# Kernel optimization log

Measured on AMD Instinct MI355X. Metric: run time of the kernel, lower is better.

The kernel has to match this reference:

```python
import jax, jax.numpy as jnp
from jax import lax

D_MODEL = 1024
BATCH = 8
SEQ = 2048
DEPTH = 2
DEC_BATCH = 128
DEC_SEQ = 4
PAST_LEN = 16384

N_MIXERS = 2
N_RET_LAYERS = (DEPTH + 1) // 2
N_SWA_LAYERS = DEPTH // 2
RET_HEADS = 4
RET_DK = 256
RET_DV = 512
RET_CHUNK = 128
SWA_Q_HEADS = 16
SWA_KV_HEADS = 4
SWA_GROUP = SWA_Q_HEADS // SWA_KV_HEADS
SWA_HEAD_DIM = 64
WINDOW = 128
SWA_BLOCK = 128
ROPE_THETA = 10000.0
D_FF = -(-8 * D_MODEL // (3 * 256)) * 256
EPS = 1e-6


F32 = jnp.float32


def rms_norm(x, gain=None):
    xf = x.astype(F32)
    y = xf * lax.rsqrt(jnp.mean(xf * xf, axis=-1, keepdims=True) + EPS)
    if gain is not None:
        y = y * gain.astype(F32)
    return y.astype(x.dtype)


def rope(x, pos, inv_freq):
    ang = pos[:, None] * inv_freq[None, :]
    cos = jnp.cos(ang)[:, None, :]
    sin = jnp.sin(ang)[:, None, :]
    xf = x.astype(F32)
    half = xf.shape[-1] // 2
    x1, x2 = xf[..., :half], xf[..., half:]
    return jnp.concatenate([x1 * cos - x2 * sin, x2 * cos + x1 * sin], axis=-1).astype(x.dtype)


def ret_inv_freq():
    return 1.0 / (ROPE_THETA ** jnp.linspace(0.0, 1.0, RET_DK // 2, dtype=F32))


def swa_inv_freq():
    return 1.0 / (ROPE_THETA ** (jnp.arange(0, SWA_HEAD_DIM, 2, dtype=F32) / SWA_HEAD_DIM))


def ret_log_decay():
    return jnp.log(1.0 - 2.0 ** (-5.0 - jnp.arange(RET_HEADS, dtype=F32)))


def retention_chunk(S, q, k, v, lg):
    C = q.shape[1]
    idx = jnp.arange(C, dtype=F32)
    diff = idx[:, None] - idx[None, :]
    decay = jnp.where(diff >= 0, jnp.exp(jnp.maximum(diff, 0.0)[None] * lg[:, None, None]), 0.0)
    scores = jnp.einsum('bihd,bjhd->bhij', q, k) * decay
    o = jnp.einsum('bhij,bjhe->bihe', scores, v)
    q_dec = q * jnp.exp((idx + 1.0)[:, None] * lg[None, :])[None, :, :, None]
    o = o + jnp.einsum('bihd,bhde->bihe', q_dec, S)
    k_dec = k * jnp.exp((C - 1.0 - idx)[:, None] * lg[None, :])[None, :, :, None]
    S_new = jnp.exp(C * lg)[None, :, None, None] * S + jnp.einsum('bjhd,bjhe->bhde', k_dec, v)
    return S_new, o


def retention_mixer(h, S0, w_in, w_out, pos0):
    B, T, _ = h.shape
    hk, hv = RET_HEADS * RET_DK, RET_HEADS * RET_DV
    proj = h @ w_in
    q = proj[..., :hk].reshape(B, T, RET_HEADS, RET_DK)
    k = proj[..., hk:2 * hk].reshape(B, T, RET_HEADS, RET_DK)
    v = proj[..., 2 * hk:2 * hk + hv].reshape(B, T, RET_HEADS, RET_DV)
    g = proj[..., 2 * hk + hv:]
    pos = pos0 + jnp.arange(T, dtype=F32)
    inv = ret_inv_freq()
    q = rope(q, pos, inv).astype(F32)
    k = rope(k, pos, inv).astype(F32) * (RET_DK ** -0.5)
    v = v.astype(F32)
    lg = ret_log_decay()
    C = RET_CHUNK if T % RET_CHUNK == 0 else T
    nc = T // C
    to_chunks = lambda a: jnp.moveaxis(a.reshape(B, nc, C, *a.shape[2:]), 1, 0)

    def step(S, xs):
        qc, kc, vc = xs
        return retention_chunk(S, qc, kc, vc, lg)

    S_fin, o = lax.scan(step, S0.astype(F32), (to_chunks(q), to_chunks(k), to_chunks(v)))
    o = jnp.moveaxis(o, 0, 1).reshape(B, T, RET_HEADS, RET_DV)
    o = rms_norm(o).reshape(B, T, hv)
    y = (jax.nn.silu(g.astype(F32)) * o).astype(h.dtype) @ w_out
    return y, S_fin


def swa_qkv(h, w_in, q_gain, k_gain, pos):
    B, T, _ = h.shape
    nq, nk = SWA_Q_HEADS * SWA_HEAD_DIM, SWA_KV_HEADS * SWA_HEAD_DIM
    proj = h @ w_in
    q = proj[..., :nq].reshape(B, T, SWA_Q_HEADS, SWA_HEAD_DIM)
    k = proj[..., nq:nq + nk].reshape(B, T, SWA_KV_HEADS, SWA_HEAD_DIM)
    v = proj[..., nq + nk:].reshape(B, T, SWA_KV_HEADS, SWA_HEAD_DIM)
    inv = swa_inv_freq()
    q = rope(rms_norm(q, q_gain), pos, inv)
    k = rope(rms_norm(k, k_gain), pos, inv)
    return q, k, v


def sink_attention(q, k, v, mask, sinks):
    s = jnp.einsum('bnqhgd,bnkhd->bnhgqk', q, k).astype(F32) * (SWA_HEAD_DIM ** -0.5)
    s = jnp.where(mask[None, :, None, None], s, -jnp.inf)
    sink = jnp.broadcast_to(sinks.astype(F32).reshape(SWA_KV_HEADS, SWA_GROUP)[None, None, :, :, None, None],
                            s.shape[:-1] + (1,))
    p = jax.nn.softmax(jnp.concatenate([s, sink], axis=-1), axis=-1)[..., :-1]
    return jnp.einsum('bnhgqk,bnkhd->bnqhgd', p.astype(v.dtype), v)


def swa_prompt(h, w_in, w_out, q_gain, k_gain, sinks):
    B, T, _ = h.shape
    q, k, v = swa_qkv(h, w_in, q_gain, k_gain, jnp.arange(T, dtype=F32))
    nb = T // SWA_BLOCK
    qb = q.reshape(B, nb, SWA_BLOCK, SWA_KV_HEADS, SWA_GROUP, SWA_HEAD_DIM)
    kb = k.reshape(B, nb, SWA_BLOCK, SWA_KV_HEADS, SWA_HEAD_DIM)
    vb = v.reshape(B, nb, SWA_BLOCK, SWA_KV_HEADS, SWA_HEAD_DIM)
    band = lambda a: jnp.concatenate([jnp.concatenate([jnp.zeros_like(a[:, :1]), a[:, :-1]], axis=1), a], axis=2)
    kband, vband = band(kb), band(vb)
    i = jnp.arange(SWA_BLOCK)[:, None]
    j = jnp.arange(2 * SWA_BLOCK)[None, :]
    d = SWA_BLOCK + i - j
    n = jnp.arange(nb)[:, None, None]
    mask = (d >= 0) & (d <= WINDOW) & ((n > 0) | (j >= SWA_BLOCK))
    o = sink_attention(qb, kband, vband, mask, sinks).reshape(B, T, SWA_Q_HEADS * SWA_HEAD_DIM)
    L = min(WINDOW, T)
    return o @ w_out, k[:, T - L:], v[:, T - L:]


def swa_sample(h, cache_k, cache_v, w_in, w_out, q_gain, k_gain, sinks):
    B, T, _ = h.shape
    q, k, v = swa_qkv(h, w_in, q_gain, k_gain, PAST_LEN + jnp.arange(T, dtype=F32))
    L = cache_k.shape[1]
    kall = jnp.concatenate([cache_k.astype(k.dtype), k], axis=1)
    vall = jnp.concatenate([cache_v.astype(v.dtype), v], axis=1)
    i = jnp.arange(T)[:, None]
    j = jnp.arange(L + T)[None, :]
    d = i - j + L
    mask = ((d >= 0) & (d <= WINDOW))[None]
    qb = q.reshape(B, 1, T, SWA_KV_HEADS, SWA_GROUP, SWA_HEAD_DIM)
    o = sink_attention(qb, kall[:, None], vall[:, None], mask, sinks).reshape(B, T, SWA_Q_HEADS * SWA_HEAD_DIM)
    return o @ w_out, kall[:, T:], vall[:, T:]


def swiglu(h, w_in, w_out):
    gu = h @ w_in
    g, u = gu[..., :D_FF], gu[..., D_FF:]
    return (jax.nn.silu(g.astype(F32)) * u.astype(F32)).astype(h.dtype) @ w_out


def setup_inputs(seed: int = 0) -> dict:
    key = jax.random.key(seed)
    ks = jax.random.split(key, 16)
    nrm = lambda k, shape, scale: jax.random.normal(k, shape, F32) * scale
    ret_in_w = 2 * RET_HEADS * RET_DK + 2 * RET_HEADS * RET_DV
    swa_in_w = (SWA_Q_HEADS + 2 * SWA_KV_HEADS) * SWA_HEAD_DIM
    buf = min(WINDOW, PAST_LEN)
    return {
        "x_prompt": nrm(ks[0], (BATCH, SEQ, D_MODEL), 1.0),
        "x_sample": nrm(ks[1], (DEC_BATCH, DEC_SEQ, D_MODEL), 1.0),
        "state_ret": nrm(ks[2], (N_RET_LAYERS, DEC_BATCH, RET_HEADS, RET_DK, RET_DV), 0.3),
        "cache_swa_k": nrm(ks[3], (N_SWA_LAYERS, DEC_BATCH, buf, SWA_KV_HEADS, SWA_HEAD_DIM), 1.0),
        "cache_swa_v": nrm(ks[4], (N_SWA_LAYERS, DEC_BATCH, buf, SWA_KV_HEADS, SWA_HEAD_DIM), 1.0),
        "norm_mix": 1.0 + nrm(ks[5], (DEPTH, D_MODEL), 0.02),
        "norm_ffn": 1.0 + nrm(ks[6], (DEPTH, D_MODEL), 0.02),
        "w_ret_in": nrm(ks[7], (N_RET_LAYERS, D_MODEL, ret_in_w), D_MODEL ** -0.5),
        "w_ret_out": nrm(ks[8], (N_RET_LAYERS, RET_HEADS * RET_DV, D_MODEL), (RET_HEADS * RET_DV) ** -0.5),
        "w_swa_in": nrm(ks[9], (N_SWA_LAYERS, D_MODEL, swa_in_w), D_MODEL ** -0.5),
        "w_swa_out": nrm(ks[10], (N_SWA_LAYERS, SWA_Q_HEADS * SWA_HEAD_DIM, D_MODEL), (SWA_Q_HEADS * SWA_HEAD_DIM) ** -0.5),
        "swa_q_norm": 1.0 + nrm(ks[11], (N_SWA_LAYERS, SWA_HEAD_DIM), 0.02),
        "swa_k_norm": 1.0 + nrm(ks[12], (N_SWA_LAYERS, SWA_HEAD_DIM), 0.02),
        "swa_sinks": nrm(ks[13], (N_SWA_LAYERS, SWA_Q_HEADS), 1.0),
        "w_ffn_in": nrm(ks[14], (DEPTH, D_MODEL, 2 * D_FF), D_MODEL ** -0.5),
        "w_ffn_out": nrm(ks[15], (DEPTH, D_FF, D_MODEL), D_FF ** -0.5),
    }


def reference(x_prompt, x_sample, state_ret, cache_swa_k, cache_swa_v, norm_mix, norm_ffn,
              w_ret_in, w_ret_out, w_swa_in, w_swa_out, swa_q_norm, swa_k_norm, swa_sinks,
              w_ffn_in, w_ffn_out):
    xp, xs = x_prompt, x_sample
    ret_p, ret_s, kp, vp, ksn, vsn = [], [], [], [], [], []
    for layer in range(DEPTH):
        hp = rms_norm(xp, norm_mix[layer])
        hs = rms_norm(xs, norm_mix[layer])
        if layer % N_MIXERS == 0:
            r = layer // N_MIXERS
            S0 = jnp.zeros((xp.shape[0], RET_HEADS, RET_DK, RET_DV), F32)
            yp, Sp = retention_mixer(hp, S0, w_ret_in[r], w_ret_out[r], 0.0)
            ys, Ss = retention_mixer(hs, state_ret[r], w_ret_in[r], w_ret_out[r], float(PAST_LEN))
            ret_p.append(Sp)
            ret_s.append(Ss)
        else:
            a = layer // N_MIXERS
            yp, k_p, v_p = swa_prompt(hp, w_swa_in[a], w_swa_out[a], swa_q_norm[a], swa_k_norm[a], swa_sinks[a])
            ys, k_s, v_s = swa_sample(hs, cache_swa_k[a], cache_swa_v[a], w_swa_in[a], w_swa_out[a],
                                      swa_q_norm[a], swa_k_norm[a], swa_sinks[a])
            kp.append(k_p)
            vp.append(v_p)
            ksn.append(k_s)
            vsn.append(v_s)
        xp = xp + yp
        xs = xs + ys
        xp = xp + swiglu(rms_norm(xp, norm_ffn[layer]), w_ffn_in[layer], w_ffn_out[layer])
        xs = xs + swiglu(rms_norm(xs, norm_ffn[layer]), w_ffn_in[layer], w_ffn_out[layer])
    new_state_ret_p = jnp.stack(ret_p, 0)
    new_state_ret_s = jnp.stack(ret_s, 0)
    new_cache_swa_k_p = jnp.stack(kp, 0)
    new_cache_swa_v_p = jnp.stack(vp, 0)
    new_cache_swa_k_s = jnp.stack(ksn, 0)
    new_cache_swa_v_s = jnp.stack(vsn, 0)
    return (xp, xs, new_state_ret_p, new_state_ret_s, new_cache_swa_k_p, new_cache_swa_v_p, new_cache_swa_k_s, new_cache_swa_v_s)
```

## Files before the change

kernel.hip:

```cpp
#include <hip/hip_runtime.h>
#include <hip/hip_cooperative_groups.h>
#include <cstdio>
#include <cstdint>
#include <cmath>
#include <cstring>
namespace cg = cooperative_groups;
namespace pg8 {
#define PG8_LAS __attribute__((address_space(3)))
typedef unsigned short bf16_t;
typedef short bf16x8 __attribute__((ext_vector_type(8)));
typedef float f32x4 __attribute__((ext_vector_type(4)));
typedef unsigned u32x4 __attribute__((ext_vector_type(4)));
constexpr int BM = 256, BK = 64, HALF = 128, HTB = HALF * BK * 2  , STAGE_BYTES = 8 * HTB, NXCD = 8, WGM = 8;

__host__ __device__ __forceinline__ int lds_byte(int r, int c) { const int st = (r >> 4) * 2 + (c >> 5), rr = r & 15, cc = c & 31, ob = rr * 64 + cc * 2; return st * 1024 + (ob ^ (((ob >> 9) & 1) << 5)); }
__host__ __device__ __forceinline__ void stage_rc(int b, int& R, int& C) { const int st = b / 1024, sb = b % 1024, swz = sb ^ (((sb >> 9) & 1) << 5); R = (st >> 1) * 16 + swz / 64; C = (st & 1) * 32 + (swz % 64) / 2; }
__host__ __device__ __forceinline__ int perm32(int rho) { const int n = rho >> 4, i = rho & 15; return 8 * (i >> 2) + 4 * n + (i & 3); }

struct Unit { int pm, pn; };
struct Gemm { const bf16_t* A; const bf16_t* Bt; int M, N, K; };

struct StaticOrder {
    int nM, nN, nwg, G, c;
    __host__ __device__ void init(int M, int N, int G_, int c_) { nM = M / BM; nN = N / BM; nwg = nM * nN; G = G_; c = c_; }
// ... 208 lines not shown
            PG8_LDA(At, 1, 1); PG8_STAGE(PG8_SB(1, 0), b3, voffB); PG8_STAGE(PG8_SB(1, 1), b3 + hstep, voffB); PG8_STAGE(PG8_SA(1, 0), a3, voffA);
            PG8_WAIT_V(8); PG8_WAIT_L(0); PG8_BAR; PG8_MMA(1, 0, At, B0); PG8_MMA(1, 1, At, B1); PG8_BAR; PG8_SCHED;
            } else {
            PG8_LDB(B0, 0, 0); PG8_SCHED; PG8_LDA(At, 0, 0); PG8_STAGE(PG8_SA(1, 1), a1 + hstep, voffA);
            PG8_WAIT_L(8); PG8_BAR; PG8_WAIT_L(0); PG8_MMA(0, 0, At, B0); PG8_BAR; PG8_SCHED;
            PG8_LDB(B1, 0, 1); PG8_STAGE(PG8_SB(0, 0), b2, voffB);
            PG8_BAR; PG8_WAIT_L(0); PG8_MMA(0, 1, At, B1); PG8_BAR;
            PG8_LDA(At, 0, 1); PG8_STAGE(PG8_SA(0, 0), a2, voffA);
            PG8_BAR; PG8_WAIT_L(0); PG8_MMA(1, 0, At, B0); PG8_BAR; PG8_SCHED;
            PG8_STAGE(PG8_SB(0, 1), b2 + hstep, voffB);
            PG8_WAIT_V(6); PG8_BAR; PG8_MMA(1, 1, At, B1); PG8_BAR;
            PG8_LDB(B0, 1, 0); PG8_SCHED; PG8_LDA(At, 1, 0); PG8_STAGE(PG8_SA(0, 1), a2 + hstep, voffA);
            PG8_WAIT_L(8); PG8_BAR; PG8_WAIT_L(0); PG8_MMA(0, 0, At, B0); PG8_BAR; PG8_SCHED;
            PG8_LDB(B1, 1, 1); PG8_STAGE(PG8_SB(1, 0), b3, voffB);
            PG8_BAR; PG8_WAIT_L(0); PG8_MMA(0, 1, At, B1); PG8_BAR;
            PG8_LDA(At, 1, 1); PG8_STAGE(PG8_SA(1, 0), a3, voffA);
            PG8_BAR; PG8_WAIT_L(0); PG8_MMA(1, 0, At, B0); PG8_BAR; PG8_SCHED;
            PG8_STAGE(PG8_SB(1, 1), b3 + hstep, voffB);
            PG8_WAIT_V(6); PG8_BAR; PG8_MMA(1, 1, At, B1); PG8_BAR;
            }
        }
        if constexpr (ALIGN_EPI) { if (wr == 0) PG8_BAR; }
        if constexpr (!Epi::AFTER_DRAIN) { E(acc, cur, wr, wc, fr, fq); S.done(cur); }
        if (!has_next) break;
#pragma unroll
        for (int a = 0; a < 2; ++a)
#pragma unroll
            for (int b = 0; b < 2; ++b)
#pragma unroll
                for (int m = 0; m < 4; ++m)
#pragma unroll
                    for (int n = 0; n < 2; ++n) acc[a][b][m][n] = (f32x4){0.f, 0.f, 0.f, 0.f};
        cur = nxt; cA = nA; cB = nB; ++ui;
        if constexpr (ALIGN_EPI) { if (wr == 1) PG8_BAR; }
    }
    PG8_WAIT_V(0);
    if constexpr (!ALIGN_EPI) { if (wr == 0) PG8_BAR; }
    PG8_BAR;
    if constexpr (Epi::AFTER_DRAIN) { E.fused(acc, cur, wr, wc, fr, fq, lds, wid, lane); S.done(cur); }
#undef PG8_SA
#undef PG8_SB
#undef PG8_STAGE
#undef PG8_LDA
#undef PG8_LDB
#undef PG8_MMA
#undef PG8_WAIT_V
#undef PG8_WAIT_L
#undef PG8_BAR
#undef PG8_SCHED
}
}
#define LAS __attribute__((address_space(3)))
typedef unsigned short bf16;
typedef unsigned u32x4 __attribute__((ext_vector_type(4)));
typedef unsigned u32x2 __attribute__((ext_vector_type(2)));
typedef float f32x4 __attribute__((ext_vector_type(4)));
typedef short bf16x8 __attribute__((ext_vector_type(8)));
#define LDS_WAIT() asm volatile("s_waitcnt lgkmcnt(0)" ::: "memory")

constexpr int NWAVES = 8, NTHR = 512;
constexpr int DM = 1024, NP = 16384, NS = 512, MT = NP + NS, SEQ = 2048, DFF = 2816;
constexpr float EPS = 1e-6f;
constexpr int LDS_BYTES = 147456;

constexpr size_t al256(size_t x) { return (x + 255) & ~(size_t)255; }
constexpr size_t WS_WRI = 0;
constexpr size_t WS_WRO = WS_WRI + al256(6144ull * 1024 * 2);
constexpr size_t WS_WFI0 = WS_WRO + al256(1024ull * 2048 * 2);
constexpr size_t WS_WFO0 = WS_WFI0 + al256(5632ull * 1024 * 2);
constexpr size_t WS_WFI1 = WS_WFO0 + al256(1024ull * 2816 * 2);
constexpr size_t WS_WFO1 = WS_WFI1 + al256(5632ull * 1024 * 2);
constexpr size_t WS_WSI = WS_WFO1 + al256(1024ull * 2816 * 2);
constexpr size_t WS_WSO = WS_WSI + al256(1536ull * 1024 * 2);
constexpr size_t WS_XB = WS_WSO + al256(1024ull * 1024 * 2);
constexpr size_t WS_BIG = WS_XB + al256((size_t)MT * 1024 * 2);
constexpr size_t WS_OB = WS_BIG + al256((size_t)MT * 6144 * 2);
constexpr size_t WS_SS = WS_OB + al256((size_t)MT * 2048 * 2);
constexpr size_t WS_SSO = WS_SS + al256(4ull * MT * 4);
constexpr size_t WS_TRC = WS_SSO + al256((size_t)MT * 4 * 4);
constexpr size_t WS_TRS = WS_TRC + al256(2052ull * 128 * 4);
constexpr size_t WS_TSC = WS_TRS + al256(2052ull * 128 * 4);
constexpr size_t WS_TSS = WS_TSC + al256(2052ull * 32 * 4);
constexpr size_t WS_END = WS_TSS + al256(2052ull * 32 * 4);
constexpr size_t OUT_Y = 0, OUT_SP = (size_t)MT * 1024, OUT_SS = OUT_SP + 8ull * 4 * 256 * 512, OUT_KP = OUT_SS + 128ull * 4 * 256 * 512,
                 OUT_VP = OUT_KP + 8ull * 128 * 256, OUT_KS = OUT_VP + 8ull * 128 * 256, OUT_VS = OUT_KS + 128ull * 128 * 256, OUT_END = OUT_VS + 128ull * 128 * 256;

struct Params {
    const float* in[16]; float* out; unsigned char* ws;
    double invR[128]; double invS[32];
    float lg2[4];
    int ph_lo, ph_hi;
};

__device__ __forceinline__ unsigned f2bf(float f) { unsigned u = __builtin_bit_cast(unsigned, f); return (u + 0x7fffu + ((u >> 16) & 1u)) >> 16; }
__device__ __forceinline__ unsigned pk2(float lo, float hi) { return pg8::cvt_pk_bf16(lo, hi); }
__device__ __forceinline__ float bf2f(unsigned short b) { return __builtin_bit_cast(float, (unsigned)b << 16); }
__device__ __forceinline__ float bflo(unsigned w) { return __builtin_bit_cast(float, w << 16); }
__device__ __forceinline__ float bfhi(unsigned w) { return __builtin_bit_cast(float, w & 0xffff0000u); }
__device__ __forceinline__ float wave_sum(float v) {
#pragma unroll
    for (int o = 1; o < 64; o <<= 1) v += __shfl_xor(v, o);
    return v;
}
__device__ __forceinline__ f32x4 mfma16(bf16x8 a, bf16x8 b, f32x4 c) { return __builtin_amdgcn_mfma_f32_16x16x32_bf16(a, b, c, 0, 0, 0); }

__device__ __forceinline__ void transpose_item(const float* W, int K, int N, const float* gain, bf16* WT, int n0, int drow0, int k0, LAS float* scr, int lane) {
#pragma unroll 8
    for (int i = 0; i < 32; ++i) { const int kk = 2 * i + (lane >> 5); const float g = gain ? gain[k0 + kk] : 1.0f; scr[kk * 33 + (lane & 31)] = W[(size_t)(k0 + kk) * N + n0 + (lane & 31)] * g; }
    LDS_WAIT();
    const int c = lane & 7;
#pragma unroll
    for (int j = 0; j < 4; ++j) { const int n = (lane >> 3) + 8 * j; const LAS float* s = scr + (8 * c) * 33 + n;
        u32x4 o; o.x = pk2(s[0 * 33], s[1 * 33]); o.y = pk2(s[2 * 33], s[3 * 33]); o.z = pk2(s[4 * 33], s[5 * 33]); o.w = pk2(s[6 * 33], s[7 * 33]);
        *(u32x4*)(WT + (size_t)(drow0 + n) * K + k0 + 8 * c) = o; }
    LDS_WAIT();
}
__device__ __forceinline__ void transpose_mat(const float* W, int K, int N, const float* gain, bf16* WT, int mode, int r, LAS float* scr, int lane) {
    const int nblk = N / 32, kb = r / nblk, nb = r % nblk, n0 = 32 * nb; int d0 = n0;
    if (mode == 1) { d0 = (n0 < DFF) ? (n0 / 128) * 256 + (n0 % 128) : ((n0 - DFF) / 128) * 256 + 128 + ((n0 - DFF) % 128); }
    else if (mode == 2) { const int pn = n0 / 256, r256 = n0 % 256, wc = r256 / 64, bj = (r256 % 64) / 32; d0 = 256 * pn + 128 * bj + 32 * wc; }
    transpose_item(W, K, N, gain, WT, n0, d0, 64 * kb, scr, lane);
}
__device__ __forceinline__ void p0_prologue(const Params& p, LAS unsigned char* lds, int tid, int lane, int wave, int vcu, int G) {
    unsigned char* ws = p.ws;
    LAS float* scr = (LAS float*)(lds + wave * 16384);
    const int gw = vcu * NWAVES + wave, NGW = G * NWAVES;
    constexpr int I_RI = 16 * 192, I_RO = 32 * 32, I_FI = 16 * 176, I_FO = 44 * 32, I_SI = 16 * 48, I_SO = 16 * 32;
    constexpr int NITEMS = I_RI + I_RO + 2 * I_FI + 2 * I_FO + I_SI + I_SO;
    const float* nmix = p.in[5]; const float* nffn = p.in[6];
    for (int it = gw; it < NITEMS; it += NGW) {
        int r = it;
        if (r < I_RI) { transpose_mat(p.in[7], 1024, 6144, nmix, (bf16*)(ws + WS_WRI), 0, r, scr, lane); continue; } r -= I_RI;
        if (r < I_RO) { transpose_mat(p.in[8], 2048, 1024, nullptr, (bf16*)(ws + WS_WRO), 0, r, scr, lane); continue; } r -= I_RO;
        if (r < I_FI) { transpose_mat(p.in[14], 1024, 5632, nffn, (bf16*)(ws + WS_WFI0), 1, r, scr, lane); continue; } r -= I_FI;
        if (r < I_FO) { transpose_mat(p.in[15], 2816, 1024, nullptr, (bf16*)(ws + WS_WFO0), 0, r, scr, lane); continue; } r -= I_FO;
        if (r < I_SI) { transpose_mat(p.in[9], 1024, 1536, nmix + 1024, (bf16*)(ws + WS_WSI), 2, r, scr, lane); continue; } r -= I_SI;
        if (r < I_SO) { transpose_mat(p.in[10], 1024, 1024, nullptr, (bf16*)(ws + WS_WSO), 0, r, scr, lane); continue; } r -= I_SO;
        if (r < I_FI) { transpose_mat(p.in[14] + (size_t)1024 * 5632, 1024, 5632, nffn + 1024, (bf16*)(ws + WS_WFI1), 1, r, scr, lane); continue; } r -= I_FI;
        transpose_mat(p.in[15] + (size_t)2816 * 1024, 2816, 1024, nullptr, (bf16*)(ws + WS_WFO1), 0, r, scr, lane);
    }
    float* cR = (float*)(ws + WS_TRC); float* sR = (float*)(ws + WS_TRS); float* cS = (float*)(ws + WS_TSC); float* sS = (float*)(ws + WS_TSS);
    for (int idx = vcu * NTHR + tid; idx < 2052 * 160; idx += G * NTHR) {
        const int pi = idx / 160, c = idx % 160; const double pos = (pi < 2048) ? (double)pi : (double)(16384 + (pi - 2048));
        double rev = pos * ((c < 128) ? p.invR[c] : p.invS[c - 128]); rev -= __builtin_rint(rev);
        const float cv = __builtin_amdgcn_cosf((float)rev), sv = __builtin_amdgcn_sinf((float)rev);
        if (c < 128) { cR[pi * 128 + c] = cv; sR[pi * 128 + c] = sv; } else { cS[pi * 32 + c - 128] = cv; sS[pi * 32 + c - 128] = sv; }
    }
    bf16* XB = (bf16*)(ws + WS_XB); float* ss = (float*)(ws + WS_SS); float* sso = (float*)(ws + WS_SSO);
    for (int m = gw; m < MT; m += NGW) {
        const float* xr = (m < NP) ? p.in[0] + (size_t)m * DM : p.in[1] + (size_t)(m - NP) * DM;
        f32x4 v[4]; float s = 0.f;
#pragma unroll
        for (int j = 0; j < 4; ++j) { v[j] = ((const f32x4*)xr)[lane + 64 * j]; s += (v[j][0] * v[j][0] + v[j][1] * v[j][1]) + (v[j][2] * v[j][2] + v[j][3] * v[j][3]); }
        s = wave_sum(s);
#pragma unroll
        for (int j = 0; j < 4; ++j) { u32x2 o; o.x = pk2(v[j][0], v[j][1]); o.y = pk2(v[j][2], v[j][3]); ((u32x2*)(XB + (size_t)m * DM))[lane + 64 * j] = o; }
        if (lane == 0) { ss[m] = s; ss[MT + m] = 0.f; ss[2 * MT + m] = 0.f; ss[3 * MT + m] = 0.f; }
        if (lane < 4) sso[m * 4 + lane] = 0.f;
    }
}

constexpr int RQ_STR = 264, RV_STR = 72;
constexpr int RL_Q = 0, RL_K = 33792, RL_VT = 67584, RL_VD = 76800, RL_P = 86016, RL_ST = 95232;
__device__ __forceinline__ void ret_prompt_unit(LAS unsigned char* lds, const bf16* QKVG, bf16* OB, float* sso, float* state_out, int bh, int es, float lg2, int tid) {
    const int lane = tid & 63, w = __builtin_amdgcn_readfirstlane(tid >> 6), li = lane & 15, lq = lane >> 4;
    const int b = bh >> 2, h = bh & 3;
    LAS bf16* Ql = (LAS bf16*)(lds + RL_Q); LAS bf16* Kl = (LAS bf16*)(lds + RL_K); LAS bf16* VT = (LAS bf16*)(lds + RL_VT);
    LAS bf16* VD = (LAS bf16*)(lds + RL_VD); LAS bf16* PP = (LAS bf16*)(lds + RL_P); LAS bf16* ST = (LAS bf16*)(lds + RL_ST);
    for (int i = tid; i < 33792 / 16; i += NTHR) ((LAS u32x4*)ST)[i] = (u32x4){0u, 0u, 0u, 0u};
    f32x4 S[2][4];
#pragma unroll
    for (int a = 0; a < 2; ++a)
#pragma unroll
        for (int e = 0; e < 4; ++e) S[a][e] = (f32x4){0.f, 0.f, 0.f, 0.f};
    const size_t rowbase = (size_t)b * SEQ;
    const bf16* qg = QKVG + rowbase * 6144 + h * 256;
    const bf16* kg = qg + 1024;
    const bf16* vg = QKVG + rowbase * 6144 + 2048 + h * 512 + es * 64;
    const int srow = tid >> 5, sch = tid & 31;
    const int vrow = tid >> 3, vch = tid & 7;
    u32x4 rq[4], rk[4], rv;
#define RET_LOAD(t0_) do { _Pragma("unroll") for (int i_ = 0; i_ < 4; ++i_) { const size_t o_ = (size_t)((t0_) + srow + 16 * i_) * 6144 + sch * 8; rq[i_] = *(const u32x4*)(qg + o_); rk[i_] = *(const u32x4*)(kg + o_); } \
        rv = *(const u32x4*)(vg + (size_t)((t0_) + vrow) * 6144 + vch * 8); } while (0)
    RET_LOAD(0);
    const int ib = w >> 1, nh = w & 1;
    const float dS = __builtin_amdgcn_exp2f(64.0f * lg2);
    for (int c = 0; c < 32; ++c) {
        const int t0 = c * 64;
#pragma unroll
        for (int i = 0; i < 4; ++i) { *(LAS u32x4*)(Ql + (srow + 16 * i) * RQ_STR + sch * 8) = rq[i]; *(LAS u32x4*)(Kl + (srow + 16 * i) * RQ_STR + sch * 8) = rk[i]; }
        { const float dec = __builtin_amdgcn_exp2f((float)(63 - vrow) * lg2);
#pragma unroll
          for (int j = 0; j < 4; ++j) { const unsigned wv = rv[j]; const int e0 = vch * 8 + 2 * j;
              VT[e0 * RV_STR + vrow] = (bf16)(wv & 0xffffu); VT[(e0 + 1) * RV_STR + vrow] = (bf16)(wv >> 16);
              VD[e0 * RV_STR + vrow] = (bf16)f2bf(bflo(wv) * dec); VD[(e0 + 1) * RV_STR + vrow] = (bf16)f2bf(bfhi(wv) * dec); } }
        __syncthreads();
        if (c + 1 < 32) RET_LOAD(t0 + 64);
        f32x4 accS[2], accO[2];
#pragma unroll
        for (int t = 0; t < 2; ++t) { accS[t] = (f32x4){0.f, 0.f, 0.f, 0.f}; accO[t] = (f32x4){0.f, 0.f, 0.f, 0.f}; }
#pragma unroll
        for (int ks = 0; ks < 8; ++ks) {
            const bf16x8 a = *(const LAS bf16x8*)(Ql + (16 * ib + li) * RQ_STR + 32 * ks + 8 * lq);
#pragma unroll
            for (int t = 0; t < 2; ++t) {
                const bf16x8 bs = *(const LAS bf16x8*)(ST + (16 * (2 * nh + t) + li) * RQ_STR + 32 * ks + 8 * lq);
                accO[t] = mfma16(a, bs, accO[t]);
                if (2 * nh + t <= ib) { const bf16x8 bk = *(const LAS bf16x8*)(Kl + (16 * (2 * nh + t) + li) * RQ_STR + 32 * ks + 8 * lq); accS[t] = mfma16(a, bk, accS[t]); }
            }
        }
#pragma unroll
        for (int t = 0; t < 2; ++t) { const int jb = 2 * nh + t, j = 16 * jb + li;
#pragma unroll
            for (int r = 0; r < 4; ++r) { const int i = 16 * ib + 4 * lq + r;
                const float val = (j <= i) ? accS[t][r] * __builtin_amdgcn_exp2f((float)(i - j) * lg2) : 0.f;
                PP[i * RV_STR + j] = (bf16)f2bf(val); } }
        __syncthreads();
        f32x4 accA[2];
#pragma unroll
        for (int t = 0; t < 2; ++t) accA[t] = (f32x4){0.f, 0.f, 0.f, 0.f};
#pragma unroll
        for (int ks = 0; ks < 2; ++ks) {
            const bf16x8 a = *(const LAS bf16x8*)(PP + (16 * ib + li) * RV_STR + 32 * ks + 8 * lq);
#pragma unroll
            for (int t = 0; t < 2; ++t) { const bf16x8 bv = *(const LAS bf16x8*)(VT + (16 * (2 * nh + t) + li) * RV_STR + 32 * ks + 8 * lq); accA[t] = mfma16(a, bv, accA[t]); }
        }
#pragma unroll
        for (int r = 0; r < 4; ++r) { const int i = 16 * ib + 4 * lq + r; const float f = __builtin_amdgcn_exp2f((float)(i + 1) * lg2);
            const size_t row = rowbase + t0 + i; float q2 = 0.f;
#pragma unroll
            for (int t = 0; t < 2; ++t) { const float o = accA[t][r] + f * accO[t][r]; q2 += o * o; OB[row * 2048 + h * 512 + es * 64 + 16 * (2 * nh + t) + li] = (bf16)f2bf(o); }
            q2 += __shfl_xor(q2, 1); q2 += __shfl_xor(q2, 2); q2 += __shfl_xor(q2, 4); q2 += __shfl_xor(q2, 8);
            if (li == 0) atomicAdd(sso + row * 4 + h, q2); }
#pragma unroll
        for (int a = 0; a < 2; ++a)
#pragma unroll
            for (int e = 0; e < 4; ++e) S[a][e] = S[a][e] * dS;
#pragma unroll
        for (int ks = 0; ks < 2; ++ks) {
            bf16x8 ka[2];
#pragma unroll
            for (int dm = 0; dm < 2; ++dm)
#pragma unroll
                for (int jj = 0; jj < 8; ++jj) ka[dm][jj] = (short)Kl[(32 * ks + 8 * lq + jj) * RQ_STR + 32 * w + 16 * dm + li];
#pragma unroll
            for (int en = 0; en < 4; ++en) { const bf16x8 bv = *(const LAS bf16x8*)(VD + (16 * en + li) * RV_STR + 32 * ks + 8 * lq);
#pragma unroll
                for (int dm = 0; dm < 2; ++dm) S[dm][en] = mfma16(ka[dm], bv, S[dm][en]); }
        }
#pragma unroll
        for (int dm = 0; dm < 2; ++dm)
#pragma unroll
            for (int en = 0; en < 4; ++en) { u32x2 o; o.x = pk2(S[dm][en][0], S[dm][en][1]); o.y = pk2(S[dm][en][2], S[dm][en][3]);
                *(LAS u32x2*)(ST + (16 * en + li) * RQ_STR + 32 * w + 16 * dm + 4 * lq) = o; }
        __syncthreads();
    }
#undef RET_LOAD
    float* so = state_out + ((size_t)bh * 256) * 512 + es * 64;
#pragma unroll
    for (int dm = 0; dm < 2; ++dm)
#pragma unroll
        for (int en = 0; en < 4; ++en)
#pragma unroll
            for (int r = 0; r < 4; ++r) so[(size_t)(32 * w + 16 * dm + 4 * lq + r) * 512 + 16 * en + li] = S[dm][en][r];
}

__device__ __forceinline__ void ret_sample_unit(LAS unsigned char* lds, const bf16* QKVG, bf16* OB, const float* state_in, float* state_out, int bh, float lg2, int tid) {
    const int lane = tid & 63, w = __builtin_amdgcn_readfirstlane(tid >> 6);
    const int b = bh >> 2, h = bh & 3;
    LAS float* qk8 = (LAS float*)lds;
    LAS float* qkd = qk8 + 2048;
    LAS float* red = qkd + 16;
    LAS float* wsm = red + 8192;
    const size_t r0 = (size_t)(NP + b * 4);
    {
        const int idx = tid * 4, which = idx >> 10, t = (idx >> 8) & 3, d = idx & 255;
        const u32x2 v = *(const u32x2*)(QKVG + (r0 + t) * 6144 + which * 1024 + h * 256 + d);
        LAS float* dst = qk8 + d * 8 + which * 4 + t;
        dst[0] = bflo(v.x); dst[8] = bfhi(v.x); dst[16] = bflo(v.y); dst[24] = bfhi(v.y);
    }
    __syncthreads();
    {
#pragma unroll
        for (int pp = 0; pp < 2; ++pp) { const int pr = 2 * w + pp, i = pr >> 2, j = pr & 3; float s = 0.f;
#pragma unroll
            for (int dd = 0; dd < 4; ++dd) { const int d = lane * 4 + dd; s += qk8[d * 8 + i] * qk8[d * 8 + 4 + j]; }
            s = wave_sum(s); if (lane == 0) qkd[pr] = s; }
    }
    const float g1 = __builtin_amdgcn_exp2f(lg2), g2 = g1 * g1, g3 = g2 * g1, g4 = g2 * g2;
    const int ec = tid & 127, dg = tid >> 7;
    f32x4 vv[4];
#pragma unroll
    for (int j = 0; j < 4; ++j) { const u32x2 v = *(const u32x2*)(QKVG + (r0 + j) * 6144 + 2048 + h * 512 + 4 * ec); vv[j] = (f32x4){bflo(v.x), bfhi(v.x), bflo(v.y), bfhi(v.y)}; }
    vv[0] = vv[0] * g3; vv[1] = vv[1] * g2; vv[2] = vv[2] * g1;
    f32x4 oa[4];
#pragma unroll
    for (int i = 0; i < 4; ++i) oa[i] = (f32x4){0.f, 0.f, 0.f, 0.f};
    const float* sin_ = state_in + ((size_t)bh * 256 + dg * 64) * 512 + 4 * ec;
    float* sout = state_out + ((size_t)bh * 256 + dg * 64) * 512 + 4 * ec;
#pragma unroll 8
    for (int dd = 0; dd < 64; ++dd) {
        const f32x4 s = *(const f32x4*)(sin_ + (size_t)dd * 512);
        const f32x4 q4 = *(const LAS f32x4*)(qk8 + (dg * 64 + dd) * 8), k4 = *(const LAS f32x4*)(qk8 + (dg * 64 + dd) * 8 + 4);
        const f32x4 sn = s * g4 + vv[0] * k4[0] + vv[1] * k4[1] + vv[2] * k4[2] + vv[3] * k4[3];
        __builtin_nontemporal_store(sn, (f32x4*)(sout + (size_t)dd * 512));
        oa[0] += s * q4[0]; oa[1] += s * q4[1]; oa[2] += s * q4[2]; oa[3] += s * q4[3];
    }
#pragma unroll
    for (int i = 0; i < 4; ++i) *(LAS f32x4*)(red + (dg * 4 + i) * 512 + 4 * ec) = oa[i];
    __syncthreads();
    {
        const int e = tid; float vj[4], o[4], q2[4];
#pragma unroll
        for (int j = 0; j < 4; ++j) vj[j] = bf2f(QKVG[(r0 + j) * 6144 + 2048 + h * 512 + e]);
        const float gp[4] = {1.0f, g1, g2, g3};
#pragma unroll
// ... 45 lines not shown
    float mx[4], den[4];
#pragma unroll
    for (int r = 0; r < 4; ++r) { float m = sink[r];
#pragma unroll
        for (int jt = 0; jt < 10; ++jt) { const int j = 16 * (jt0 + jt) + li; const bool ok = (j >= lo[r]) && (j <= hi[r]); sc[jt][r] = ok ? sc[jt][r] : -INFINITY; m = fmaxf(m, sc[jt][r]); }
        m = fmaxf(m, __shfl_xor(m, 1)); m = fmaxf(m, __shfl_xor(m, 2)); m = fmaxf(m, __shfl_xor(m, 4)); m = fmaxf(m, __shfl_xor(m, 8));
        float s = 0.f;
#pragma unroll
        for (int jt = 0; jt < 10; ++jt) { const float e = __expf(sc[jt][r] - m); sc[jt][r] = e; s += e; }
        s += __shfl_xor(s, 1); s += __shfl_xor(s, 2); s += __shfl_xor(s, 4); s += __shfl_xor(s, 8);
        mx[r] = m; den[r] = __builtin_amdgcn_rcpf(s + __expf(sink[r] - m)); }
#pragma unroll
    for (int jt = 0; jt < 10; ++jt)
#pragma unroll
        for (int r = 0; r < 4; ++r) Pw[(4 * lq + r) * AP_STR + 16 * jt + li] = (bf16)f2bf(sc[jt][r] * den[r]);
    LDS_WAIT();
    f32x4 oc[4];
#pragma unroll
    for (int dn = 0; dn < 4; ++dn) oc[dn] = (f32x4){0.f, 0.f, 0.f, 0.f};
#pragma unroll
    for (int ks = 0; ks < 5; ++ks) { const bf16x8 pa = *(const LAS bf16x8*)(Pw + li * AP_STR + 32 * ks + 8 * lq);
#pragma unroll
        for (int dn = 0; dn < 4; ++dn) { const bf16x8 bv = *(const LAS bf16x8*)(VT + (16 * dn + li) * AV_STR + 16 * jt0 + 32 * ks + 8 * lq); oc[dn] = mfma16(pa, bv, oc[dn]); } }
#pragma unroll
    for (int r = 0; r < 4; ++r)
#pragma unroll
        for (int dn = 0; dn < 4; ++dn) outp[r][16 * dn + li] = (bf16)f2bf(oc[dn][r]);
    LDS_WAIT();
    (void)mx;
}
__device__ __forceinline__ void attn_prompt_unit(LAS unsigned char* lds, const bf16* QKV, bf16* AO, const float* sinks, int unit, int tid) {
    const int lane = tid & 63, w = __builtin_amdgcn_readfirstlane(tid >> 6), li = lane & 15, lq = lane >> 4;
    const int kvh = unit & 3, nb = (unit >> 2) & 15, b = unit >> 6;
    LAS bf16* Kl = (LAS bf16*)(lds + AL_K); LAS bf16* VT = (LAS bf16*)(lds + AL_VT); LAS bf16* Pw = (LAS bf16*)(lds + AL_P + w * 5376);
    const size_t rowbase = (size_t)b * SEQ; const int tb = nb * 128 - 128;
#pragma unroll
    for (int i = 0; i < 4; ++i) { const int id = tid + NTHR * i, j = id >> 3, ch = id & 7; const int t = tb + j;
        u32x4 kv = (u32x4){0u, 0u, 0u, 0u}, vv = (u32x4){0u, 0u, 0u, 0u};
        if (t >= 0) { const bf16* src = QKV + (rowbase + t) * 1536 + 1024 + kvh * 64 + ch * 8; kv = *(const u32x4*)src; vv = *(const u32x4*)(src + 256); }
        *(LAS u32x4*)(Kl + j * AK_STR + ch * 8) = kv;
#pragma unroll
        for (int k = 0; k < 4; ++k) { VT[(ch * 8 + 2 * k) * AV_STR + j] = (bf16)(vv[k] & 0xffffu); VT[(ch * 8 + 2 * k + 1) * AV_STR + j] = (bf16)(vv[k] >> 16); } }
    __syncthreads();
#pragma unroll 1
    for (int it = 0; it < 4; ++it) { const int id = w * 4 + it, g = id >> 3, qt = id & 7, hq = kvh * 4 + g;
        const size_t qrow0 = rowbase + nb * 128 + 16 * qt;
        const bf16* qp = QKV + (qrow0 + li) * 1536 + hq * 64;
        int lo[4], hi[4]; float sk[4]; bf16* op[4]; const float sv = sinks[hq];
#pragma unroll
        for (int r = 0; r < 4; ++r) { const int i = 16 * qt + 4 * lq + r; lo[r] = (nb > 0) ? i : (i > 128 ? i : 128); hi[r] = i + 128; sk[r] = sv; op[r] = AO + (qrow0 + 4 * lq + r) * 1024 + hq * 64; }
        attn_item(Kl, VT, Pw, qp, qt & ~1, lo, hi, sk, op, li, lq); }
    __syncthreads();
}
__device__ __forceinline__ void attn_sample_unit(LAS unsigned char* lds, const bf16* QKV, bf16* AO, const float* sinks, const float* ck, const float* cv, float* ok, float* ov, int unit, int tid) {
    const int lane = tid & 63, w = __builtin_amdgcn_readfirstlane(tid >> 6), li = lane & 15, lq = lane >> 4;
    const int kvh = unit & 3, b = unit >> 2;
    LAS bf16* Kl = (LAS bf16*)(lds + AL_K); LAS bf16* VT = (LAS bf16*)(lds + AL_VT); LAS bf16* Pw = (LAS bf16*)(lds + AL_P);
#pragma unroll
    for (int i = 0; i < 4; ++i) { const int id = tid + NTHR * i, j = id >> 4, ch = id & 15;
        const size_t so = ((size_t)(b * 128 + j) * 4 + kvh) * 64 + ch * 4;
        const f32x4 kf = *(const f32x4*)(ck + so), vf = *(const f32x4*)(cv + so);
        if (j >= 4) { const size_t d_ = ((size_t)(b * 128 + j - 4) * 4 + kvh) * 64 + ch * 4; *(f32x4*)(ok + d_) = kf; *(f32x4*)(ov + d_) = vf; }
        u32x2 kb; kb.x = pk2(kf[0], kf[1]); kb.y = pk2(kf[2], kf[3]); *(LAS u32x2*)(Kl + j * AK_STR + ch * 4) = kb;
#pragma unroll
        for (int k = 0; k < 4; ++k) VT[(ch * 4 + k) * AV_STR + j] = (bf16)f2bf(vf[k]); }
    if (tid < 256) { const int j = 128 + (tid >> 3), ch = tid & 7;
        u32x4 kv = (u32x4){0u, 0u, 0u, 0u}, vv = (u32x4){0u, 0u, 0u, 0u};
        if (j < 132) { const bf16* src = QKV + (size_t)(NP + b * 4 + (j - 128)) * 1536 + 1024 + kvh * 64 + ch * 8; kv = *(const u32x4*)src; vv = *(const u32x4*)(src + 256); }
        *(LAS u32x4*)(Kl + j * AK_STR + ch * 8) = kv;
#pragma unroll
        for (int k = 0; k < 4; ++k) { VT[(ch * 8 + 2 * k) * AV_STR + j] = (bf16)(vv[k] & 0xffffu); VT[(ch * 8 + 2 * k + 1) * AV_STR + j] = (bf16)(vv[k] >> 16); } }
    __syncthreads();
    if (w == 0) {
        const int gA = li >> 2, tA = li & 3;
        const bf16* qp = QKV + (size_t)(NP + b * 4 + tA) * 1536 + (kvh * 4 + gA) * 64;
        int lo[4], hi[4]; float sk[4]; bf16* op[4];
#pragma unroll
        for (int r = 0; r < 4; ++r) { const int rr = 4 * lq + r, g = rr >> 2, t = rr & 3; lo[r] = t; hi[r] = t + 128; sk[r] = sinks[kvh * 4 + g]; op[r] = AO + (size_t)(NP + b * 4 + t) * 1024 + (kvh * 4 + g) * 64; }
        attn_item(Kl, VT, Pw, qp, 0, lo, hi, sk, op, li, lq);
    }
    __syncthreads();
}

__global__ void __launch_bounds__(NTHR) hybrid_fwd(Params p) {
    extern __shared__ __attribute__((aligned(16))) unsigned char lds_raw[];
    LAS unsigned char* lds = (LAS unsigned char*)lds_raw;
    cg::grid_group grid = cg::this_grid();
    const int tid = threadIdx.x, lane = tid & 63, wave = __builtin_amdgcn_readfirstlane(tid >> 6);
    const int G = gridDim.x, bx = blockIdx.x, vcu = (G % 8 == 0) ? (bx % 8) * (G / 8) + bx / 8 : bx;
    unsigned char* ws = p.ws; float* out = p.out;
    bf16* XB = (bf16*)(ws + WS_XB); bf16* BIG = (bf16*)(ws + WS_BIG); bf16* OB = (bf16*)(ws + WS_OB);
    float* ss = (float*)(ws + WS_SS); float* sso = (float*)(ws + WS_SSO);
    const int lo = p.ph_lo, hi = p.ph_hi;
#define IN(k) (lo <= (k) && (k) < hi)
#define SEAM(k) do { if (IN(k) && IN((k) + 1)) grid.sync(); } while (0)
    if (IN(0)) p0_prologue(p, lds, tid, lane, wave, vcu, G);
    SEAM(0);
    if (IN(1)) {
        pg8::Gemm g{XB, (const bf16*)(ws + WS_WRI), MT, 6144, 1024}; pg8::StaticOrder S; S.init(MT, 6144, G, bx);
        pg8::EpiRetIn E{BIG, ss, (const float*)(ws + WS_TRC), (const float*)(ws + WS_TRS)};
        pg8::gemm_phase<pg8::EpiRetIn, pg8::StaticOrder, true, true>(lds, g, S, E);
    }
    SEAM(1);
    if (IN(2)) {
        for (int u = vcu; u < 256; u += G) ret_prompt_unit(lds, BIG, OB, sso, out + OUT_SP, u >> 3, u & 7, p.lg2[(u >> 3) & 3], tid);
        __syncthreads();
        for (int u = vcu; u < 512; u += G) ret_sample_unit(lds, BIG, OB, p.in[2], out + OUT_SS, u, p.lg2[u & 3], tid);
    }
    SEAM(2);
    if (IN(3)) ret_norm_pass(BIG, OB, sso, vcu * NWAVES + wave, G * NWAVES, lane);
    SEAM(3);
    if (IN(4)) {
        pg8::Gemm g{OB, (const bf16*)(ws + WS_WRO), MT, 1024, 2048}; pg8::StaticOrder S; S.init(MT, 1024, G, bx);
        pg8::EpiRes E{p.in[0], p.in[1], out, XB, ss + MT};
        pg8::gemm_phase<pg8::EpiRes, pg8::StaticOrder, true, true>(lds, g, S, E);
    }
    SEAM(4);
    if (IN(5)) {
        pg8::Gemm g{XB, (const bf16*)(ws + WS_WFI0), MT, 5632, 1024}; pg8::StaticOrder S; S.init(MT, 5632, G, bx);
        pg8::EpiSwiglu E{BIG, ss + MT};
        pg8::gemm_phase<pg8::EpiSwiglu, pg8::StaticOrder, true, true>(lds, g, S, E);
    }
    SEAM(5);
    if (IN(6)) {
        pg8::Gemm g{BIG, (const bf16*)(ws + WS_WFO0), MT, 1024, 2816}; pg8::StaticOrder S; S.init(MT, 1024, G, bx);
        pg8::EpiRes E{out, out + (size_t)NP * DM, out, XB, ss + 2 * MT};
        pg8::gemm_phase<pg8::EpiRes, pg8::StaticOrder, true, true>(lds, g, S, E);
    }
    SEAM(6);
    if (IN(7)) {
        pg8::Gemm g{XB, (const bf16*)(ws + WS_WSI), MT, 1536, 1024}; pg8::StaticOrder S; S.init(MT, 1536, G, bx);
        pg8::EpiSwaIn E{BIG, ss + 2 * MT, (const float*)(ws + WS_TSC), (const float*)(ws + WS_TSS), p.in[11], p.in[12], out + OUT_KP, out + OUT_VP, out + OUT_KS, out + OUT_VS};
        pg8::gemm_phase<pg8::EpiSwaIn, pg8::StaticOrder, true, true>(lds, g, S, E);
    }
    SEAM(7);
    if (IN(8)) {
        for (int u = vcu; u < 512; u += G) attn_prompt_unit(lds, BIG, OB, p.in[13], u, tid);
        for (int u = vcu; u < 512; u += G) attn_sample_unit(lds, BIG, OB, p.in[13], p.in[3], p.in[4], out + OUT_KS, out + OUT_VS, u, tid);
    }
    SEAM(8);
    if (IN(9)) {
        pg8::Gemm g{OB, (const bf16*)(ws + WS_WSO), MT, 1024, 1024}; pg8::StaticOrder S; S.init(MT, 1024, G, bx);
        pg8::EpiRes E{out, out + (size_t)NP * DM, out, XB, ss + 3 * MT};
        pg8::gemm_phase<pg8::EpiRes, pg8::StaticOrder, true, true>(lds, g, S, E);
    }
    SEAM(9);
    if (IN(10)) {
        pg8::Gemm g{XB, (const bf16*)(ws + WS_WFI1), MT, 5632, 1024}; pg8::StaticOrder S; S.init(MT, 5632, G, bx);
        pg8::EpiSwiglu E{BIG, ss + 3 * MT};
        pg8::gemm_phase<pg8::EpiSwiglu, pg8::StaticOrder, true, true>(lds, g, S, E);
    }
    SEAM(10);
    if (IN(11)) {
        pg8::Gemm g{BIG, (const bf16*)(ws + WS_WFO1), MT, 1024, 2816}; pg8::StaticOrder S; S.init(MT, 1024, G, bx);
        pg8::EpiRes E{out, out + (size_t)NP * DM, out, nullptr, nullptr};
        pg8::gemm_phase<pg8::EpiRes, pg8::StaticOrder, true, true>(lds, g, S, E);
    }
#undef IN
#undef SEAM
}

#ifndef N_LAUNCHES
#define N_LAUNCHES 1
#endif
extern "C" void kernel_launch(void* const* d_in, const int* in_sizes, int n_in, void* d_out, int out_size, void* d_ws, size_t ws_size, hipStream_t stream) {
    static int grid = 0;
    if (grid == 0) {
        if (n_in != 16 || (size_t)out_size != OUT_END || ws_size < WS_END) { fprintf(stderr, "kernel_launch: unexpected shapes (n_in %d out %d ws %zu need %zu)\n", n_in, out_size, ws_size, (size_t)WS_END); grid = -1; return; }
        int dev = 0, cus = 0, per_cu = 0;
        (void)hipGetDevice(&dev); (void)hipDeviceGetAttribute(&cus, hipDeviceAttributeMultiprocessorCount, dev);
        if (hipFuncSetAttribute((const void*)hybrid_fwd, hipFuncAttributeMaxDynamicSharedMemorySize, LDS_BYTES) != hipSuccess) { fprintf(stderr, "kernel_launch: hipFuncSetAttribute failed\n"); grid = -1; return; }
        if (hipOccupancyMaxActiveBlocksPerMultiprocessor(&per_cu, (const void*)hybrid_fwd, NTHR, LDS_BYTES) != hipSuccess || per_cu < 1) { fprintf(stderr, "kernel_launch: occupancy query says %d\n", per_cu); per_cu = 1; }
        (void)hipGetLastError();
        grid = cus * 1;
        if (grid <= 0) grid = 256;
    }
    if (grid < 0) return;
    Params p; memset(&p, 0, sizeof(p));
    for (int i = 0; i < 16; ++i) p.in[i] = (const float*)d_in[i];
    p.out = (float*)d_out; p.ws = (unsigned char*)d_ws;
    const double two_pi = 6.283185307179586476925286766559;
    for (int i = 0; i < 128; ++i) p.invR[i] = 1.0 / std::pow(10000.0, (double)i / 127.0) / two_pi;
    for (int i = 0; i < 32; ++i) p.invS[i] = 1.0 / std::pow(10000.0, (double)(2 * i) / 64.0) / two_pi;
    for (int h = 0; h < 4; ++h) p.lg2[h] = (float)std::log2(1.0 - std::ldexp(1.0, -5 - h));
#if N_LAUNCHES == 1
    p.ph_lo = 0; p.ph_hi = 12;
    void* args[] = {&p};
    hipError_t e = hipLaunchCooperativeKernel((const void*)hybrid_fwd, dim3(grid), dim3(NTHR), args, LDS_BYTES, stream);
    if (e != hipSuccess) fprintf(stderr, "kernel_launch: cooperative launch failed: %s (grid %d)\n", hipGetErrorString(e), grid);
#else
    for (int ph = 0; ph < 12; ++ph) { p.ph_lo = ph; p.ph_hi = ph + 1; hipLaunchKernelGGL(hybrid_fwd, dim3(grid), dim3(NTHR), LDS_BYTES, stream, p); }
#endif
}
```

Before: 2.057 ms.

## Replace cooperative grid.sync with hierarchical per-XCD atomic barrier between phases

Adds a two-level software barrier: blocks first arrive on a per-XCD counter, then one leader per XCD joins a top-level counter, with generation words used for release. This replaces grid.sync at every phase seam except the first, with the aim of cutting cross-die synchronisation latency. A control region is zeroed with an extra memset each launch. The barrier includes spin timeouts that can break out early, which risks silent incorrect ordering. Probe-only duplicate-work paths guarded by PROBE_DUP are also added but are off by default.

```diff
diff --git a/kernel.hip b/kernel.hip
--- a/kernel.hip
+++ b/kernel.hip
@@ -314,6 +314,9 @@
 constexpr size_t WS_TSC = WS_TRS + al256(2052ull * 128 * 4);
 constexpr size_t WS_TSS = WS_TSC + al256(2052ull * 32 * 4);
 constexpr size_t WS_END = WS_TSS + al256(2052ull * 32 * 4);
+constexpr size_t WS_CTL = WS_END, CTL_BYTES = 65536;
+constexpr size_t WS_SCR = WS_CTL + CTL_BYTES;
+constexpr size_t WS_TOTAL = WS_SCR;
 constexpr size_t OUT_Y = 0, OUT_SP = (size_t)MT * 1024, OUT_SS = OUT_SP + 8ull * 4 * 256 * 512, OUT_KP = OUT_SS + 128ull * 4 * 256 * 512,
                  OUT_VP = OUT_KP + 8ull * 128 * 256, OUT_KS = OUT_VP + 8ull * 128 * 256, OUT_VS = OUT_KS + 128ull * 128 * 256, OUT_END = OUT_VS + 128ull * 128 * 256;
 
@@ -463,7 +466,7 @@
 #pragma unroll
             for (int t = 0; t < 2; ++t) { const float o = accA[t][r] + f * accO[t][r]; q2 += o * o; OB[row * 2048 + h * 512 + es * 64 + 16 * (2 * nh + t) + li] = (bf16)f2bf(o); }
             q2 += __shfl_xor(q2, 1); q2 += __shfl_xor(q2, 2); q2 += __shfl_xor(q2, 4); q2 += __shfl_xor(q2, 8);
-            if (li == 0) atomicAdd(sso + row * 4 + h, q2); }
+            if (li == 0 && sso) atomicAdd(sso + row * 4 + h, q2); }
 #pragma unroll
         for (int a = 0; a < 2; ++a)
 #pragma unroll
@@ -675,6 +678,77 @@
     __syncthreads();
 }
 
+#define XB_TMO      128
+#define XB_XCNT(j)  (256  + 64 * (j))
+#define XB_XSUB(j)  (1280 + 64 * (j))
+#define XB_XGEN(j)  (2304 + 64 * (j))
+#define XB_TOP      3328
+#define XB_TOPGEN   3392
+#define XCD_BAR_WORDS 3456
+#define XB_SPIN_CAP (1u << 18)
+
+__device__ __forceinline__ unsigned xb_ld(unsigned* p)              { return __hip_atomic_load(p, __ATOMIC_RELAXED, __HIP_MEMORY_SCOPE_AGENT); }
+__device__ __forceinline__ unsigned xb_add(unsigned* p, unsigned v) { return __hip_atomic_fetch_add(p, v, __ATOMIC_RELAXED, __HIP_MEMORY_SCOPE_AGENT); }
+__device__ __forceinline__ unsigned xb_xcc_id() { return (unsigned)__builtin_amdgcn_s_getreg((3 << 11) | 20) & 0xFu; }
+#define XB_SPIN(cond, bar) do { unsigned _sp = 0; while (cond) { __builtin_amdgcn_s_sleep(1); \
+    if ((++_sp & 255u) == 0u) { if (xb_ld(&(bar)[XB_TMO])) break; if (_sp > XB_SPIN_CAP) { atomicAdd(&(bar)[XB_TMO], 1u); break; } } } } while (0)
+
+struct XcdBarrier {
+    unsigned* bar; unsigned x;
+    volatile LAS unsigned* st;
+};
+
+__device__ __forceinline__ XcdBarrier xcd_barrier_post(unsigned* bar, volatile LAS unsigned* st) {
+    XcdBarrier b; b.bar = bar; b.x = xb_xcc_id(); b.st = st;
+    if (threadIdx.x == 0) (void)xb_add(&bar[XB_XCNT(b.x)], 1u);
+    return b;
+}
+__device__ __forceinline__ void xcd_barrier_complete(unsigned* bar, unsigned x, unsigned& nloc, unsigned& nx) {
+    const unsigned G = gridDim.x * gridDim.y * gridDim.z;
+    unsigned sum, cnt, mine, sp = 0u;
+    for (;;) {
+        sum = 0u; cnt = 0u; mine = 0u;
+#pragma unroll
+        for (unsigned j = 0; j < 16; ++j) { const unsigned c = xb_ld(&bar[XB_XCNT(j)]); sum += c; cnt += (c > 0u) ? 1u : 0u; mine = (j == x) ? c : mine; }
+        if (sum == G) break;
+        __builtin_amdgcn_s_sleep(1);
+        if ((++sp & 255u) == 0u) { if (xb_ld(&bar[XB_TMO])) break; if (sp > XB_SPIN_CAP) { atomicAdd(&bar[XB_TMO], 1u); break; } }
+    }
+    nloc = mine > 0u ? mine : 1u; nx = cnt > 0u ? cnt : 1u;
+}
+
+__device__ __forceinline__ void xcd_barrier(const XcdBarrier& b) {
+    asm volatile("s_waitcnt vmcnt(0)" ::: "memory");
+    __syncthreads();
+    if (threadIdx.x == 0) {
+        unsigned* bar = b.bar;
+        __builtin_amdgcn_s_waitcnt(0);
+        unsigned nloc = b.st[0], nx = b.st[1];
+        if (nloc == 0u) { xcd_barrier_complete(bar, b.x, nloc, nx); b.st[0] = nloc; b.st[1] = nx; }
+        const unsigned old = xb_add(&bar[XB_XSUB(b.x)], 1u);
+        const unsigned gen = old / nloc;
+        if (old + 1u == (gen + 1u) * nloc) {
+            __builtin_amdgcn_fence(__ATOMIC_RELEASE, "agent");
+            asm volatile("s_waitcnt vmcnt(0)" ::: "memory");
+            const unsigned og = xb_add(&bar[XB_TOP], 1u);
+            const unsigned tg = og / nx;
+            if (og + 1u == (tg + 1u) * nx) xb_add(&bar[XB_TOPGEN], 1u);
+            else XB_SPIN(xb_ld(&bar[XB_TOPGEN]) == tg, bar);
+            __builtin_amdgcn_fence(__ATOMIC_ACQUIRE, "agent");
+            xb_add(&bar[XB_XGEN(b.x)], 1u);
+            asm volatile("s_waitcnt vmcnt(0)" ::: "memory");
+        } else {
+            XB_SPIN(xb_ld(&bar[XB_XGEN(b.x)]) == gen, bar);
+            __builtin_amdgcn_fence(__ATOMIC_ACQUIRE, "agent");
+            asm volatile("s_waitcnt vmcnt(0)" ::: "memory");
+        }
+    }
+    __syncthreads();
+}
+
+#ifndef PROBE_DUP
+#define PROBE_DUP 0
+#endif
 __global__ void __launch_bounds__(NTHR) hybrid_fwd(Params p) {
     extern __shared__ __attribute__((aligned(16))) unsigned char lds_raw[];
     LAS unsigned char* lds = (LAS unsigned char*)lds_raw;
@@ -685,9 +759,17 @@
     bf16* XB = (bf16*)(ws + WS_XB); bf16* BIG = (bf16*)(ws + WS_BIG); bf16* OB = (bf16*)(ws + WS_OB);
     float* ss = (float*)(ws + WS_SS); float* sso = (float*)(ws + WS_SSO);
     const int lo = p.ph_lo, hi = p.ph_hi;
+    volatile LAS unsigned* bst = (volatile LAS unsigned*)(lds + LDS_BYTES - 64);
+    if (tid < 2) bst[tid] = 0u;
+    __syncthreads();
+    XcdBarrier bar = xcd_barrier_post((unsigned*)(ws + WS_CTL), bst);
 #define IN(k) (lo <= (k) && (k) < hi)
-#define SEAM(k) do { if (IN(k) && IN((k) + 1)) grid.sync(); } while (0)
-    if (IN(0)) p0_prologue(p, lds, tid, lane, wave, vcu, G);
+#define SEAM(k) do { if (IN(k) && IN((k) + 1)) { if ((k) == 0) grid.sync(); else xcd_barrier(bar); } } while (0)
+    if (IN(0)) { p0_prologue(p, lds, tid, lane, wave, vcu, G);
+#if PROBE_DUP & 1
+        __syncthreads(); p0_prologue(p, lds, tid, lane, wave, vcu, G);
+#endif
+    }
     SEAM(0);
     if (IN(1)) {
         pg8::Gemm g{XB, (const bf16*)(ws + WS_WRI), MT, 6144, 1024}; pg8::StaticOrder S; S.init(MT, 6144, G, bx);
@@ -696,8 +778,15 @@
     }
     SEAM(1);
     if (IN(2)) {
+#if PROBE_DUP & 2
+        for (int u = vcu; u < 256; u += G) ret_prompt_unit(lds, BIG, OB, nullptr, out + OUT_SP, u >> 3, u & 7, p.lg2[(u >> 3) & 3], tid);
+        __syncthreads();
+#endif
         for (int u = vcu; u < 256; u += G) ret_prompt_unit(lds, BIG, OB, sso, out + OUT_SP, u >> 3, u & 7, p.lg2[(u >> 3) & 3], tid);
         __syncthreads();
+#if PROBE_DUP & 4
+        for (int u = vcu; u < 512; u += G) ret_sample_unit(lds, BIG, OB, p.in[2], out + OUT_SS, u, p.lg2[u & 3], tid);
+#endif
         for (int u = vcu; u < 512; u += G) ret_sample_unit(lds, BIG, OB, p.in[2], out + OUT_SS, u, p.lg2[u & 3], tid);
     }
     SEAM(2);
@@ -713,10 +802,21 @@
         pg8::Gemm g{XB, (const bf16*)(ws + WS_WFI0), MT, 5632, 1024}; pg8::StaticOrder S; S.init(MT, 5632, G, bx);
         pg8::EpiSwiglu E{BIG, ss + MT};
         pg8::gemm_phase<pg8::EpiSwiglu, pg8::StaticOrder, true, true>(lds, g, S, E);
+#if PROBE_DUP & 64
+        __syncthreads();
+        pg8::gemm_phase<pg8::EpiSwiglu, pg8::StaticOrder, true, true>(lds, g, S, E);
+#endif
     }
     SEAM(5);
+#if PROBE_DUP & 256
+    for (int k_ = 0; k_ < 10; ++k_) grid.sync();
+#endif
     if (IN(6)) {
         pg8::Gemm g{BIG, (const bf16*)(ws + WS_WFO0), MT, 1024, 2816}; pg8::StaticOrder S; S.init(MT, 1024, G, bx);
+#if PROBE_DUP & 128
+        { pg8::EpiRes E2{out, out + (size_t)NP * DM, (float*)(ws + WS_SCR), (bf16*)(ws + WS_SCR + (size_t)MT * 4096), nullptr};
+          pg8::gemm_phase<pg8::EpiRes, pg8::StaticOrder, true, true>(lds, g, S, E2); __syncthreads(); }
+#endif
         pg8::EpiRes E{out, out + (size_t)NP * DM, out, XB, ss + 2 * MT};
         pg8::gemm_phase<pg8::EpiRes, pg8::StaticOrder, true, true>(lds, g, S, E);
     }
@@ -728,6 +828,12 @@
     }
     SEAM(7);
     if (IN(8)) {
+#if PROBE_DUP & 16
+        for (int u = vcu; u < 512; u += G) attn_prompt_unit(lds, BIG, OB, p.in[13], u, tid);
+#endif
+#if PROBE_DUP & 32
+        for (int u = vcu; u < 512; u += G) attn_sample_unit(lds, BIG, OB, p.in[13], p.in[3], p.in[4], out + OUT_KS, out + OUT_VS, u, tid);
+#endif
         for (int u = vcu; u < 512; u += G) attn_prompt_unit(lds, BIG, OB, p.in[13], u, tid);
         for (int u = vcu; u < 512; u += G) attn_sample_unit(lds, BIG, OB, p.in[13], p.in[3], p.in[4], out + OUT_KS, out + OUT_VS, u, tid);
     }
@@ -759,7 +865,7 @@
 extern "C" void kernel_launch(void* const* d_in, const int* in_sizes, int n_in, void* d_out, int out_size, void* d_ws, size_t ws_size, hipStream_t stream) {
     static int grid = 0;
     if (grid == 0) {
-        if (n_in != 16 || (size_t)out_size != OUT_END || ws_size < WS_END) { fprintf(stderr, "kernel_launch: unexpected shapes (n_in %d out %d ws %zu need %zu)\n", n_in, out_size, ws_size, (size_t)WS_END); grid = -1; return; }
+        if (n_in != 16 || (size_t)out_size != OUT_END || ws_size < WS_TOTAL) { fprintf(stderr, "kernel_launch: unexpected shapes (n_in %d out %d ws %zu need %zu)\n", n_in, out_size, ws_size, (size_t)WS_TOTAL); grid = -1; return; }
         int dev = 0, cus = 0, per_cu = 0;
         (void)hipGetDevice(&dev); (void)hipDeviceGetAttribute(&cus, hipDeviceAttributeMultiprocessorCount, dev);
         if (hipFuncSetAttribute((const void*)hybrid_fwd, hipFuncAttributeMaxDynamicSharedMemorySize, LDS_BYTES) != hipSuccess) { fprintf(stderr, "kernel_launch: hipFuncSetAttribute failed\n"); grid = -1; return; }
@@ -769,6 +875,7 @@
         if (grid <= 0) grid = 256;
     }
     if (grid < 0) return;
+    if (hipMemsetAsync((char*)d_ws + WS_CTL, 0, CTL_BYTES, stream) != hipSuccess) { fprintf(stderr, "kernel_launch: memset failed\n"); return; }
     Params p; memset(&p, 0, sizeof(p));
     for (int i = 0; i < 16; ++i) p.in[i] = (const float*)d_in[i];
     p.out = (float*)d_out; p.ws = (unsigned char*)d_ws;
```

Result: faster. 1.794 ms (-12.8%).
